# Optimization experiments

Hardware: AMD Instinct MI355X
Metric: run time of the kernel (lower is better)

The kernel has to match this reference:

```python
import math
import jax, jax.numpy as jnp
from jax import lax
import numpy as np

D_MODEL = 4096
BATCH = 32
SEQ = 256
DEPTH = 4
DEC_BATCH = 2
DEC_SEQ = 4096
PAST_LEN = 512

GRID_W = 64
HEAD_DIM = 128
ATTN_WIDTH = D_MODEL // 2
N_HEADS = ATTN_WIDTH // HEAD_DIM
N_KV_HEADS = N_HEADS // 4
KV_WIDTH = N_KV_HEADS * HEAD_DIM
SSM_WIDTH = D_MODEL // 4
SSM_GROUP = 16
N_SSM_GROUPS = SSM_WIDTH // SSM_GROUP
SSM_STATE = 64
FFT_WIDTH = D_MODEL // 4
N_FFT_GROUPS = 4
FFT_GROUP = FFT_WIDTH // N_FFT_GROUPS
MIX_WIDTH = ATTN_WIDTH + SSM_WIDTH + FFT_WIDTH
IN_SIZES = (ATTN_WIDTH, KV_WIDTH, KV_WIDTH, ATTN_WIDTH, SSM_WIDTH, SSM_WIDTH, FFT_WIDTH, FFT_WIDTH)
IN_WIDTH = 2 * ATTN_WIDTH + 2 * KV_WIDTH + 2 * SSM_WIDTH + 2 * FFT_WIDTH
Q_BLOCK = 128
ROPE_THETA = 10000.0
ROPE_PAIRS = HEAD_DIM // 4
NORM_EPS = 1e-6


def rms_norm(x, g):
    xf = x.astype(jnp.float32)
    y = xf * lax.rsqrt(jnp.mean(xf * xf, axis=-1, keepdims=True) + NORM_EPS)
    return (y * g.astype(jnp.float32)).astype(x.dtype)


def grid_angles(n_tokens):
    rows = n_tokens // GRID_W
    row = jnp.repeat(jnp.arange(rows, dtype=jnp.float32), GRID_W)
    col = jnp.tile(jnp.arange(GRID_W, dtype=jnp.float32), rows)
    inv = ROPE_THETA ** (-jnp.arange(ROPE_PAIRS, dtype=jnp.float32) / ROPE_PAIRS)
    return row[:, None] * inv[None, :], col[:, None] * inv[None, :]


def rope_1d(x, ang):
    r = ang.shape[-1]
    x1, x2 = x[..., :r], x[..., r:]
    cos = jnp.cos(ang)[None, :, None, :]
    sin = jnp.sin(ang)[None, :, None, :]
    return jnp.concatenate([x1 * cos - x2 * sin, x1 * sin + x2 * cos], axis=-1)


def axial_rope(x, row_ang, col_ang):
    half = HEAD_DIM // 2
    xf = x.astype(jnp.float32)
    out = jnp.concatenate([rope_1d(xf[..., :half], row_ang), rope_1d(xf[..., half:], col_ang)], axis=-1)
    return out.astype(x.dtype)


def blocked_attention(q, k, v):
    bsz, lq = q.shape[0], q.shape[1]
    nb = lq // Q_BLOCK
    grp = N_HEADS // N_KV_HEADS
    qb = q.reshape(bsz, nb, Q_BLOCK, N_KV_HEADS, grp, HEAD_DIM).transpose(1, 0, 2, 3, 4, 5)
    scale = HEAD_DIM ** -0.5

    def one_block(qblk):
        s = jnp.einsum('bqkgd,bskd->bkgqs', qblk, k, preferred_element_type=jnp.float32) * scale
        p = jax.nn.softmax(s, axis=-1)
        return jnp.einsum('bkgqs,bskd->bqkgd', p.astype(v.dtype), v)

    o = lax.map(one_block, qb)
    return o.transpose(1, 0, 2, 3, 4, 5).reshape(bsz, lq, N_HEADS * HEAD_DIM)


def zoh(lam_re, lam_im, log_step, b_re, b_im):
    lr = lam_re.astype(jnp.float32)
    li = lam_im.astype(jnp.float32)
    dt = jnp.exp(log_step.astype(jnp.float32))[:, None]
    mag = jnp.exp(lr * dt)
    ang = li * dt
    ab_re, ab_im = mag * jnp.cos(ang), mag * jnp.sin(ang)
    nr, ni = ab_re - 1.0, ab_im
    den = lr * lr + li * li
    f_re = (nr * lr + ni * li) / den
    f_im = (ni * lr - nr * li) / den
    br, bi = b_re.astype(jnp.float32), b_im.astype(jnp.float32)
    bb_re = f_re[..., None] * br - f_im[..., None] * bi
    bb_im = f_re[..., None] * bi + f_im[..., None] * br
    return ab_re, ab_im, bb_re, bb_im


def linrec_combine(e1, e2):
    a1r, a1i, b1r, b1i = e1
    a2r, a2i, b2r, b2i = e2
    return (a2r * a1r - a2i * a1i,
            a2r * a1i + a2i * a1r,
            a2r * b1r - a2i * b1i + b2r,
            a2r * b1i + a2i * b1r + b2i)


def ssm_direction(u, lam_re, lam_im, log_step, b_re, b_im, c_re, c_im, h0_re, h0_im, reverse):
    ab_re, ab_im, bb_re, bb_im = zoh(lam_re, lam_im, log_step, b_re, b_im)
    if reverse:
        u = jnp.flip(u, axis=1)
    bu_re = jnp.einsum('blgc,gpc->blgp', u, bb_re)
    bu_im = jnp.einsum('blgc,gpc->blgp', u, bb_im)
    a_re = jnp.broadcast_to(ab_re, bu_re.shape)
    a_im = jnp.broadcast_to(ab_im, bu_im.shape)
    cum_r, cum_i, s_r, s_i = lax.associative_scan(linrec_combine, (a_re, a_im, bu_re, bu_im), axis=1)
    h0r = h0_re.astype(jnp.float32)[:, None]
    h0i = h0_im.astype(jnp.float32)[:, None]
    h_r = cum_r * h0r - cum_i * h0i + s_r
    h_i = cum_r * h0i + cum_i * h0r + s_i
    y = (jnp.einsum('blgp,gcp->blgc', h_r, c_re.astype(jnp.float32))
         - jnp.einsum('blgp,gcp->blgc', h_i, c_im.astype(jnp.float32)))
    if reverse:
        y = jnp.flip(y, axis=1)
    return y, h_r[:, -1], h_i[:, -1]


def ssm_branch(u, p, h0):
    bsz, length = u.shape[0], u.shape[1]
    uf = u.astype(jnp.float32).reshape(bsz, length, N_SSM_GROUPS, SSM_GROUP)
    y_f, fr, fi = ssm_direction(uf, p['lam_re'][0], p['lam_im'][0], p['log_step'][0], p['b_re'][0], p['b_im'][0],
                                p['c_re'][0], p['c_im'][0], h0[0][0], h0[0][1], False)
    y_b, br, bi = ssm_direction(uf, p['lam_re'][1], p['lam_im'][1], p['log_step'][1], p['b_re'][1], p['b_im'][1],
                                p['c_re'][1], p['c_im'][1], h0[1][0], h0[1][1], True)
    y = ((y_f + y_b).reshape(bsz, length, SSM_WIDTH)
         + p['d_skip'].astype(jnp.float32) * uf.reshape(bsz, length, SSM_WIDTH))
    z = y.astype(u.dtype) @ p['w_glu']
    a, g = jnp.split(z, 2, axis=-1)
    return a * jax.nn.sigmoid(g), ((fr, fi), (br, bi))


def fourier_branch(f, w_fft):
    bsz, length = f.shape[0], f.shape[1]
    fg = f.astype(jnp.float32).reshape(bsz, length, N_FFT_GROUPS, FFT_GROUP)
    mixed = jnp.real(jnp.fft.fft2(fg, axes=(1, 3), norm='ortho'))
    return mixed.reshape(bsz, length, FFT_WIDTH).astype(f.dtype) @ w_fft


def modulated_input(x, cvec, p):
    mod = jax.nn.silu(cvec) @ p['w_mod'] + p['b_mod']
    shift, scale, gate = jnp.split(mod[:, None, :], 3, axis=-1)
    h = rms_norm(x, p['norm_g']) * (1 + scale) + shift
    return h @ p['w_in'], gate


def split_proj(proj):
    idx = np.cumsum(IN_SIZES)[:-1].tolist()
    return jnp.split(proj, idx, axis=-1)


def mixer_layer(x, cvec, p, ctx_k=None, ctx_v=None, h0=None, angles=None):
    bsz, length = x.shape[0], x.shape[1]
    proj, gate = modulated_input(x, cvec, p)
    q, k, v, g_attn, u, g_ssm, f, g_fft = split_proj(proj)
    q = rms_norm(q.reshape(bsz, length, N_HEADS, HEAD_DIM), p['q_norm'])
    k = rms_norm(k.reshape(bsz, length, N_KV_HEADS, HEAD_DIM), p['k_norm'])
    v = v.reshape(bsz, length, N_KV_HEADS, HEAD_DIM)
    if angles is None:
        keys, vals = k, v
        zeros = jnp.zeros((bsz, N_SSM_GROUPS, SSM_STATE), jnp.float32)
        h0 = ((zeros, zeros), (zeros, zeros))
    else:
        q = axial_rope(q, angles[0], angles[1])
        k = axial_rope(k, angles[0], angles[1])
        keys = jnp.concatenate([ctx_k.astype(k.dtype), k], axis=1)
        vals = jnp.concatenate([ctx_v.astype(v.dtype), v], axis=1)
    attn = blocked_attention(q, keys, vals) * jax.nn.silu(g_attn)
    ssm, finals = ssm_branch(u, p, h0)
    ssm = ssm * jax.nn.silu(g_ssm)
    four = fourier_branch(f, p['w_fft']) * jax.nn.silu(g_fft)
    out = jnp.concatenate([attn, ssm.astype(attn.dtype), four.astype(attn.dtype)], axis=-1) @ p['w_out']
    return x + gate * out, k, v, finals


def layer_params(l, norm_g, w_mod, b_mod, w_in, q_norm, k_norm, lam_re, lam_im, log_step,
                 b_re, b_im, c_re, c_im, d_skip, w_glu, w_fft, w_out):
    return dict(norm_g=norm_g[l], w_mod=w_mod[l], b_mod=b_mod[l], w_in=w_in[l],
                q_norm=q_norm[l], k_norm=k_norm[l], lam_re=lam_re[l], lam_im=lam_im[l],
                log_step=log_step[l], b_re=b_re[l], b_im=b_im[l], c_re=c_re[l], c_im=c_im[l],
                d_skip=d_skip[l], w_glu=w_glu[l], w_fft=w_fft[l], w_out=w_out[l])


def setup_inputs(seed: int = 0) -> dict:
    key = jax.random.key(seed)
    ks = jax.random.split(key, 32)
    f32 = jnp.float32

    def nrm(k, shape, s):
        return s * jax.random.normal(k, shape, f32)

    n_idx = jnp.arange(SSM_STATE, dtype=f32)
    ssm_shape = (DEPTH, 2, N_SSM_GROUPS, SSM_STATE)
    state_shape = (DEC_BATCH, DEPTH, N_SSM_GROUPS, SSM_STATE)
    kv_shape = (DEC_BATCH, DEPTH, PAST_LEN, N_KV_HEADS, HEAD_DIM)
    return {
        'x_prompt': nrm(ks[0], (BATCH, SEQ, D_MODEL), 1.0),
        'x_sample': nrm(ks[1], (DEC_BATCH, DEC_SEQ, D_MODEL), 1.0),
        'cache_k': nrm(ks[2], kv_shape, 1.0),
        'cache_v': nrm(ks[3], kv_shape, 1.0),
        'state_fwd_re': nrm(ks[4], state_shape, 0.5),
        'state_fwd_im': nrm(ks[5], state_shape, 0.5),
        'state_bwd_re': nrm(ks[6], state_shape, 0.5),
        'state_bwd_im': nrm(ks[7], state_shape, 0.5),
        'c': nrm(ks[8], (DEC_BATCH, D_MODEL), 1.0),
        'c_ctx': nrm(ks[9], (D_MODEL,), 1.0),
        'norm_g': 1.0 + nrm(ks[10], (DEPTH, D_MODEL), 0.02),
        'w_mod': nrm(ks[11], (DEPTH, D_MODEL, 3 * D_MODEL), 0.5 * D_MODEL ** -0.5),
        'b_mod': nrm(ks[12], (DEPTH, 3 * D_MODEL), 0.01),
        'w_in': nrm(ks[13], (DEPTH, D_MODEL, IN_WIDTH), D_MODEL ** -0.5),
        'q_norm': 1.0 + nrm(ks[14], (DEPTH, HEAD_DIM), 0.02),
        'k_norm': 1.0 + nrm(ks[15], (DEPTH, HEAD_DIM), 0.02),
        'lam_re': -0.5 + nrm(ks[16], ssm_shape, 0.01),
        'lam_im': math.pi * n_idx + nrm(ks[17], ssm_shape, 0.01),
        'log_step': jax.random.uniform(ks[18], (DEPTH, 2, N_SSM_GROUPS), f32,
                                       minval=math.log(1e-3), maxval=math.log(1e-1)),
        'b_re': nrm(ks[19], (DEPTH, 2, N_SSM_GROUPS, SSM_STATE, SSM_GROUP), (2 * SSM_GROUP) ** -0.5),
        'b_im': nrm(ks[20], (DEPTH, 2, N_SSM_GROUPS, SSM_STATE, SSM_GROUP), (2 * SSM_GROUP) ** -0.5),
        'c_re': nrm(ks[21], (DEPTH, 2, N_SSM_GROUPS, SSM_GROUP, SSM_STATE), (2 * SSM_STATE) ** -0.5),
# ... rest of the reference not shown
```

## Files before the change

kernel.hip:

```cpp
#include <hip/hip_runtime.h>
#include <cstdio>
#include <cstdint>

#ifndef MK_ONE_LAUNCH
#define MK_ONE_LAUNCH 1
#endif

#ifndef GEMM1_ALIGN
#define GEMM1_ALIGN true
#endif
#ifndef DUP_MASK
#define DUP_MASK 0
#endif
#define DUP(k) for (int rep_ = 0; rep_ < (((DUP_MASK) >> (k)) & 1) + 1; ++rep_)
#define LAS __attribute__((address_space(3)))
#define GAS __attribute__((address_space(1)))
typedef unsigned short bf16;
typedef unsigned v4u __attribute__((ext_vector_type(4)));
typedef unsigned v2u __attribute__((ext_vector_type(2)));
typedef float f32x4 __attribute__((ext_vector_type(4)));
typedef float f32x2 __attribute__((ext_vector_type(2)));
typedef short bf16x8 __attribute__((ext_vector_type(8)));
typedef short s16x4 __attribute__((ext_vector_type(4)));
typedef float f32x16 __attribute__((ext_vector_type(16)));
// ... 29 lines not shown
constexpr size_t WS_P = 1350 * MiB;
constexpr size_t WS_WFP = 1386 * MiB;
constexpr int PK = 1152; constexpr size_t ZPART = (size_t)1 << 22;
constexpr size_t WS_DELTA = 1414 * MiB;
constexpr size_t WS_XBF = 1542 * MiB;
constexpr size_t WS_XBF2 = 1702 * MiB;
constexpr size_t WS_KC = 1670 * MiB;
constexpr size_t WS_VC = 1686 * MiB;
constexpr size_t WS_DELTA2 = 1830 * MiB;
constexpr size_t WS_END = 1958 * MiB;
constexpr int CW_BAR = 4096;

constexpr int LDS_BYTES = 147456;
constexpr int MISC_OFF = 143360;
constexpr int NWAVES = 8;

#define LDS_WAIT() asm volatile("s_waitcnt lgkmcnt(0)" ::: "memory")
#define VM_WAIT() asm volatile("s_waitcnt vmcnt(0)" ::: "memory")
#define RLX_AGENT __ATOMIC_RELAXED, __HIP_MEMORY_SCOPE_AGENT

__device__ __forceinline__ int tid_of(int wv) { int t = wv * 64 + (int)__builtin_amdgcn_mbcnt_hi(~0u, __builtin_amdgcn_mbcnt_lo(~0u, 0u)); asm volatile("" : "+v"(t)); return t; }
__device__ __forceinline__ unsigned cvt_pk_bf16(float lo, float hi) { unsigned r; asm volatile("v_cvt_pk_bf16_f32 %0, %1, %2" : "=v"(r) : "v"(lo), "v"(hi)); return r; }
__device__ __forceinline__ float bf_lo(unsigned w) { return __uint_as_float(w << 16); }
__device__ __forceinline__ float bf_hi(unsigned w) { return __uint_as_float(w & 0xffff0000u); }
__device__ __forceinline__ float silu_f(float x) { return x * __builtin_amdgcn_rcpf(1.0f + __expf(-x)); }
__device__ __forceinline__ float sigmoid_f(float x) { return __builtin_amdgcn_rcpf(1.0f + __expf(-x)); }
__device__ __forceinline__ float shflx(float v, int lane, int o) { return __int_as_float(__builtin_amdgcn_ds_bpermute((lane ^ o) << 2, __float_as_int(v))); }
__device__ __forceinline__ float wave_sum(float v, int lane) {
#pragma unroll
    for (int o = 1; o < 64; o <<= 1) v += shflx(v, lane, o);
    return v;
}

namespace pg8 {
constexpr int BM = 256, BK = 64, HALF = 128, HTB = HALF * BK * 2, STAGE_BYTES = 8 * HTB, NXCD = 8, WGM = 8;
__host__ __device__ __forceinline__ int lds_byte(int r, int c) { const int st = (r >> 4) * 2 + (c >> 5), rr = r & 15, cc = c & 31, ob = rr * 64 + cc * 2; return st * 1024 + (ob ^ (((ob >> 9) & 1) << 5)); }
__host__ __device__ __forceinline__ void stage_rc(int b, int& R, int& C) { const int st = b / 1024, sb = b % 1024, swz = sb ^ (((sb >> 9) & 1) << 5); R = (st >> 1) * 16 + swz / 64; C = (st & 1) * 32 + (swz % 64) / 2; }
__host__ __device__ __forceinline__ int perm32(int rho) { const int n = rho >> 4, i = rho & 15; return 8 * (i >> 2) + 4 * n + (i & 3); }

struct Unit { const char* a; const char* b; char* c; int ldc; int pm, pn, z, kt; };

struct GemmOrder {
    int nM, nN, nwg, G, c, kt; const char* A; const char* B; size_t atile, btile;
    __device__ void init(int M, int N, int G_, int c_, const void* A_, int lda, const void* B_, int ldb, int K) { kt = K / BK; nM = M / BM; nN = N / BM; nwg = nM * nN; G = G_; c = c_; A = (const char*)A_; B = (const char*)B_; atile = (size_t)BM * lda * 2; btile = (size_t)BM * ldb * 2; }
    __device__ bool next(int i, Unit& u) const {
        const long L = (long)i * G + c; if (L >= nwg) return false;
        int wgid = (int)L; const int xcd = wgid % NXCD; { const int q = nwg / NXCD, r = nwg % NXCD, off = wgid / NXCD; wgid = (xcd < r ? xcd * (q + 1) : r * (q + 1) + (xcd - r) * q) + off; }
        const int nig = WGM * nN, gid = wgid / nig, fm = gid * WGM, gsz = (nM - fm) < WGM ? (nM - fm) : WGM;
        u.pm = fm + ((wgid % nig) % gsz); u.pn = (wgid % nig) / gsz; u.z = 0; u.c = nullptr; u.ldc = 0; u.kt = kt;
        u.a = A + (size_t)u.pm * atile; u.b = B + (size_t)u.pn * btile; return true;
    }
};
template <class O> struct SliceOrder { O g; int i0, cnt; __device__ bool next(int i, Unit& u) const { if (i >= cnt) return false; return g.next(i0 + i, u); } };
struct OneUnit { Unit u0; __device__ bool next(int i, Unit& u) const { if (i != 0) return false; u = u0; return true; } };

template <class Epi, class Sched, bool ALIGN_EPI = true>
__device__ __forceinline__ void gemm_phase(LAS unsigned char* lds, const int wv, const int lda, const int ldb, const Sched& S, const Epi& E) {
    const int tid = tid_of(wv);
    const int wid = __builtin_amdgcn_readfirstlane(tid >> 6), lane = tid & 63, wr = wid >> 2, wc = wid & 3, fr = lane & 15, fq = lane >> 4;
    unsigned voffA[2], voffB[2];
#pragma unroll
    for (int i = 0; i < 2; ++i) { int R, C; stage_rc(tid * 16 + i * 8192, R, C); const int Rb = Epi::PERM ? ((R & ~31) + perm32(R & 31)) : R;
        voffA[i] = (unsigned)(R * lda + C) * 2u; voffB[i] = (unsigned)(Rb * ldb + C) * 2u; }
    (void)fr; (void)fq;
    const size_t kstep = (size_t)(BK * 2);
    const unsigned hstepA = (unsigned)HALF * lda * 2u, hstepB = (unsigned)HALF * ldb * 2u;
    const unsigned ldsw = (unsigned)wid * 1024u;
    const int aoff = lds_byte(wr * 64 + fr, fq * 8), boff = lds_byte(wc * 32 + fr, fq * 8);
#define PG8_SA(b, h) (((b) * 2 + (h)) * HTB)
#define PG8_SB(b, h) ((4 + (b) * 2 + (h)) * HTB)
#define PG8_STAGE(bufoff, gbase, voff) do { _Pragma("unroll") for (int _i = 0; _i < 2; ++_i) \
        __builtin_amdgcn_global_load_lds((const unsigned*)((const char*)(gbase) + (voff)[_i]), (LAS unsigned*)(lds + (bufoff) + ldsw + _i * 8192), 16, 0, 0); } while (0)
#define PG8_LDA(dst, b, h) do { _Pragma("unroll") for (int m = 0; m < 4; ++m) _Pragma("unroll") for (int k = 0; k < 2; ++k) dst[m][k] = *(const LAS bf16x8*)(lds + PG8_SA(b, h) + aoff + m * 2048 + k * 1024); } while (0)
#define PG8_LDB(dst, b, h) do { _Pragma("unroll") for (int n = 0; n < 2; ++n) _Pragma("unroll") for (int k = 0; k < 2; ++k) dst[n][k] = *(const LAS bf16x8*)(lds + PG8_SB(b, h) + boff + n * 2048 + k * 1024); } while (0)
#define PG8_MMA(ai, bj, At, Bt) do { __builtin_amdgcn_s_setprio(1); _Pragma("unroll") for (int m = 0; m < 4; ++m) _Pragma("unroll") for (int n = 0; n < 2; ++n) _Pragma("unroll") for (int k = 0; k < 2; ++k) \
        acc[ai][bj][m][n] = __builtin_amdgcn_mfma_f32_16x16x32_bf16(Bt[n][k], At[m][k], acc[ai][bj][m][n], 0, 0, 0); __builtin_amdgcn_s_setprio(0); } while (0)
#define PG8_WAIT_V(n) asm volatile("s_waitcnt vmcnt(" #n ")" ::: "memory")
#define PG8_WAIT_L(n) asm volatile("s_waitcnt lgkmcnt(" #n ")" ::: "memory")
#define PG8_BAR __builtin_amdgcn_s_barrier()
#define PG8_SCHED __builtin_amdgcn_sched_barrier(0)
    int ui = 0, nt;
    const char* cA; const char* cB;
    { Unit u0; if (!S.next(0, u0)) return; cA = u0.a; cB = u0.b; nt = u0.kt; }
    f32x4 acc[2][2][4][2];
#pragma unroll
    for (int a = 0; a < 2; ++a)
#pragma unroll
        for (int b = 0; b < 2; ++b)
#pragma unroll
            for (int m = 0; m < 4; ++m)
#pragma unroll
                for (int n = 0; n < 2; ++n) acc[a][b][m][n] = (f32x4){0.f, 0.f, 0.f, 0.f};
    bf16x8 At[4][2], B0[2][2], B1[2][2];
    PG8_STAGE(PG8_SB(0, 0), cB, voffB); PG8_STAGE(PG8_SB(0, 1), cB + hstepB, voffB); PG8_STAGE(PG8_SA(0, 0), cA, voffA); PG8_STAGE(PG8_SA(0, 1), cA + hstepA, voffA);
    if (wr == 1) PG8_BAR;
    PG8_WAIT_V(2); PG8_BAR;
    PG8_STAGE(PG8_SB(1, 0), cB + kstep, voffB); PG8_STAGE(PG8_SA(1, 0), cA + kstep, voffA); PG8_STAGE(PG8_SB(1, 1), cB + hstepB + kstep, voffB);
    PG8_WAIT_V(6); PG8_BAR;
    for (;;) {
        bool has_next; const char* nA; const char* nB; int nnt;
        { Unit nx; has_next = S.next(ui + 1, nx); nA = has_next ? nx.a : cA; nB = has_next ? nx.b : cB; nnt = has_next ? nx.kt : nt; }
        for (int t = 0; t < nt; t += 2) {
            const bool last = (t == nt - 2);
            const char* a1 = cA + (size_t)(t + 1) * kstep;
            const char* a2 = last ? nA : cA + (size_t)(t + 2) * kstep; const char* b2 = last ? nB : cB + (size_t)(t + 2) * kstep;
            const char* a3 = a2 + kstep; const char* b3 = b2 + kstep;
// ... 37 lines not shown
}

struct EpiProj {
    static constexpr bool PERM = true;
    bf16* proj; bf16* a2;
    __device__ __forceinline__ void operator()(const f32x4 (&acc)[2][2][4][2], const Unit& u, int wr, int wc, int fr, int fq) const {
        const int pn = u.pn; const bool gate = (pn >= 12 && pn < 20) || (pn >= 24 && pn < 28) || (pn >= 32); const bool isu = (pn >= 20 && pn < 24);
        const int row0 = u.pm * BM + wr * 64 + fr, col0 = pn * BM + wc * 32 + 8 * fq;
#pragma unroll
        for (int ai = 0; ai < 2; ++ai)
#pragma unroll
            for (int m = 0; m < 4; ++m) { const int row = row0 + ai * HALF + m * 16;
#pragma unroll
                for (int bj = 0; bj < 2; ++bj) { f32x4 v0 = acc[ai][bj][m][0], v1 = acc[ai][bj][m][1];
                    if (gate) {
#pragma unroll
                        for (int j = 0; j < 4; ++j) { v0[j] = silu_f(v0[j]); v1[j] = silu_f(v1[j]); } }
                    v4u w; w.x = cvt_pk_bf16(v0[0], v0[1]); w.y = cvt_pk_bf16(v0[2], v0[3]); w.z = cvt_pk_bf16(v1[0], v1[1]); w.w = cvt_pk_bf16(v1[2], v1[3]);
                    const int col = col0 + bj * HALF;
                    bf16* dst;
                    if (isu) { const int g = (col - OFF_U) >> 4, c0 = col & 15; dst = a2 + ((size_t)(g * 1024 + (row >> 4)) * 512 + (row & 15) * 16 + c0); }
                    else dst = proj + (size_t)row * INW + col;
                    *(v4u*)dst = w; } }
    }
};
struct EpiBf16 {
    static constexpr bool PERM = true;
    float scale;
    __device__ __forceinline__ void operator()(const f32x4 (&acc)[2][2][4][2], const Unit& u, int wr, int wc, int fr, int fq) const {
        bf16* base = (bf16*)u.c; const int ldc = u.ldc; const int row0 = wr * 64 + fr, col0 = wc * 32 + 8 * fq;
#pragma unroll
        for (int ai = 0; ai < 2; ++ai)
#pragma unroll
            for (int m = 0; m < 4; ++m) { bf16* rowp = base + (size_t)(row0 + ai * HALF + m * 16) * ldc + col0;
#pragma unroll
                for (int bj = 0; bj < 2; ++bj) { const f32x4 v0 = acc[ai][bj][m][0] * scale, v1 = acc[ai][bj][m][1] * scale;
                    v4u w; w.x = cvt_pk_bf16(v0[0], v0[1]); w.y = cvt_pk_bf16(v0[2], v0[3]); w.z = cvt_pk_bf16(v1[0], v1[1]); w.w = cvt_pk_bf16(v1[2], v1[3]);
                    *(v4u*)(rowp + bj * HALF) = w; } }
    }
};
struct EpiBf16X {
    static constexpr bool PERM = true;
    float scale; int aoff, boff;
    __device__ __forceinline__ void operator()(const f32x4 (&acc)[2][2][4][2], const Unit& u, int wr, int wc, int fr, int fq) const {
        bf16* base = (bf16*)u.c; const int ldc = u.ldc; const int row0 = wr * 64 + fr, col0 = wc * 32 + 8 * fq;
#pragma unroll
        for (int ai = 0; ai < 2; ++ai)
#pragma unroll
            for (int m = 0; m < 4; ++m) { bf16* rowp = base + (ai * aoff + (row0 + m * 16) * ldc + col0);
#pragma unroll
                for (int bj = 0; bj < 2; ++bj) { const f32x4 v0 = acc[ai][bj][m][0] * scale, v1 = acc[ai][bj][m][1] * scale;
                    v4u w; w.x = cvt_pk_bf16(v0[0], v0[1]); w.y = cvt_pk_bf16(v0[2], v0[3]); w.z = cvt_pk_bf16(v1[0], v1[1]); w.w = cvt_pk_bf16(v1[2], v1[3]);
                    *(v4u*)(rowp + bj * boff) = w; } }
    }
};
struct EpiF32 {
    static constexpr bool PERM = false;
    __device__ __forceinline__ void operator()(const f32x4 (&acc)[2][2][4][2], const Unit& u, int wr, int wc, int fr, int fq) const {
        float* base = (float*)u.c; const int ldc = u.ldc; const int row0 = wr * 64 + fr, col0 = wc * 32 + 4 * fq;
#pragma unroll
        for (int ai = 0; ai < 2; ++ai)
#pragma unroll
            for (int m = 0; m < 4; ++m) { float* rowp = base + (size_t)(row0 + ai * HALF + m * 16) * ldc + col0;
#pragma unroll
                for (int bj = 0; bj < 2; ++bj)
#pragma unroll
                    for (int n = 0; n < 2; ++n) *(f32x4*)(rowp + bj * HALF + n * 16) = acc[ai][bj][m][n]; }
    }
};
struct EpiLdsS {
    static constexpr bool PERM = true;
    LAS unsigned char* lds;
    __device__ __forceinline__ void operator()(const f32x4 (&acc)[2][2][4][2], const Unit& u, int wr, int wc, int fr, int fq) const {
        asm volatile("s_waitcnt vmcnt(0)" ::: "memory"); __builtin_amdgcn_s_barrier();
        const int row0 = wr * 64 + fr, ch0 = wc * 4 + fq; (void)u;
#pragma unroll
        for (int ai = 0; ai < 2; ++ai)
#pragma unroll
            for (int m = 0; m < 4; ++m) { const int r = row0 + ai * HALF + m * 16;
#pragma unroll
                for (int bj = 0; bj < 2; ++bj) { const f32x4 v0 = acc[ai][bj][m][0], v1 = acc[ai][bj][m][1];
                    v4u w; w.x = cvt_pk_bf16(v0[0], v0[1]); w.y = cvt_pk_bf16(v0[2], v0[3]); w.z = cvt_pk_bf16(v1[0], v1[1]); w.w = cvt_pk_bf16(v1[2], v1[3]);
                    *(LAS v4u*)(lds + r * 512 + (((ch0 + bj * 16) ^ fr) << 4)) = w; } }
    }
};
struct EpiSsmY {
    static constexpr bool PERM = true;
    bf16* yssm;
    __device__ __forceinline__ void operator()(const f32x4 (&acc)[2][2][4][2], const Unit& u, int wr, int wc, int fr, int fq) const {
        const int row0 = u.z + wr * 64 + fr, col0 = wc * 32 + 8 * fq, g = u.pn;
#pragma unroll
        for (int ai = 0; ai < 2; ++ai)
#pragma unroll
            for (int m = 0; m < 4; ++m) { const int chunk = row0 + ai * HALF + m * 16;
#pragma unroll
                for (int bj = 0; bj < 2; ++bj) { const f32x4 v0 = acc[ai][bj][m][0], v1 = acc[ai][bj][m][1];
                    v4u w; w.x = cvt_pk_bf16(v0[0], v0[1]); w.y = cvt_pk_bf16(v0[2], v0[3]); w.z = cvt_pk_bf16(v1[0], v1[1]); w.w = cvt_pk_bf16(v1[2], v1[3]);
                    const int col = col0 + bj * HALF, i = col >> 4, c0 = col & 15;
                    *(v4u*)(yssm + (size_t)(chunk * 16 + i) * 1024 + g * 16 + c0) = w; } }
    }
};
struct EpiGlu {
    static constexpr bool PERM = true;
    const bf16* proj; bf16* mix;
    __device__ __forceinline__ void operator()(const f32x4 (&acc)[2][2][4][2], const Unit& u, int wr, int wc, int fr, int fq) const {
        const int row0 = u.pm * BM + wr * 64 + fr, col0 = u.pn * HALF + wc * 32 + 8 * fq;
// ... 589 lines not shown
    if (lat) {
#pragma unroll
        for (int i = 0; i < 16; ++i) { const f32x4 nr = ar * er - ai * ei + sr[i], ni = ar * ei + ai * er + si[i]; er = nr; ei = ni; }
        T[(blk * 32 + sub) * 2] = er; T[(blk * 32 + sub) * 2 + 1] = ei;
        __syncthreads();
        if (tid < 32) { const int b = mt - 2; const size_t si0 = (((size_t)b * 4 + l) * 64 + g) * 64 + p0;
            f32x4 cr = *(const f32x4*)(A->in[dir ? I_SBR : I_SFR] + si0), ci = *(const f32x4*)(A->in[dir ? I_SBI : I_SFI] + si0);
            f32x4 qr = ar, qi = ai;
#pragma unroll
            for (int k = 0; k < 4; ++k) { const f32x4 t = qr * qr - qi * qi; qi = 2.f * qr * qi; qr = t; }
#pragma unroll 1
            for (int jb = 0; jb < 16; ++jb) { const int bb = dir ? 15 - jb : jb; EB[(bb * 32 + sub) * 2] = cr; EB[(bb * 32 + sub) * 2 + 1] = ci;
                const f32x4 tr = T[(bb * 32 + sub) * 2], ti = T[(bb * 32 + sub) * 2 + 1];
                const f32x4 nr = qr * cr - qi * ci + tr, ni = qr * ci + qi * cr + ti; cr = nr; ci = ni; } }
        __syncthreads();
        er = EB[(blk * 32 + sub) * 2]; ei = EB[(blk * 32 + sub) * 2 + 1];
    }
#pragma unroll
    for (int i = 0; i < 16; ++i) { const int row = rb + (dir ? 15 - i : i);
        v2u wr, wi; wr.x = cvt_pk_bf16(er.x, er.y); wr.y = cvt_pk_bf16(er.z, er.w); wi.x = cvt_pk_bf16(ei.x, ei.y); wi.y = cvt_pk_bf16(ei.z, ei.w);
        *(v2u*)(A2 + (size_t)row * 512 + ecol) = wr; *(v2u*)(A2 + (size_t)row * 512 + ecol + 64) = wi;
        const f32x4 nr = ar * er - ai * ei + sr[i], ni = ar * ei + ai * er + si[i]; er = nr; ei = ni; }
    if (!lat) { const int b = mt * 16 + blk; const size_t oi = (((size_t)b * 4 + l) * 64 + g) * 64 + p0;
        *(f32x4*)(A->out + (dir ? OUT_BRE : OUT_FRE) + oi) = er; *(f32x4*)(A->out + (dir ? OUT_BIM : OUT_FIM) + oi) = ei; }
}
__device__ __forceinline__ void ssm_step1(KAP A, int l, int un, LAS unsigned char* lds, int wv) {
    const int g = un >> 2, mt = un & 3, lg = l * 64 + g;
    pg8::OneUnit S1; S1.u0.a = (const char*)(A->ws + WS_A2) + ((size_t)g * 1024 + mt * 256) * 512 * 2; S1.u0.b = (const char*)(A->ws + WS_PMAT) + (size_t)lg * 256 * 256 * 2;
    S1.u0.c = nullptr; S1.u0.ldc = 0; S1.u0.pm = mt; S1.u0.pn = g; S1.u0.z = 0; S1.u0.kt = 4;
    pg8::EpiLdsS E{lds}; pg8::gemm_phase<pg8::EpiLdsS, pg8::OneUnit>(lds, wv, 512, 256, S1, E);
}
__device__ __forceinline__ void ssm_step2(KAP A, int l, int un, LAS unsigned char* lds, int wv) {
    const int g = un >> 2, mt = un & 3; const int tid = tid_of(wv); ssm_scan(A, l, g, mt, tid, lds);
}
__device__ __forceinline__ void ssm_step3(KAP A, int l, int un, LAS unsigned char* lds, int wv) {
    const int g = un >> 2, mt = un & 3, lg = l * 64 + g;
    pg8::OneUnit S2; S2.u0.a = (const char*)(A->ws + WS_A2) + ((size_t)g * 1024 + mt * 256) * 512 * 2; S2.u0.b = (const char*)(A->ws + WS_KG) + (size_t)lg * 256 * 512 * 2;
    S2.u0.c = nullptr; S2.u0.ldc = 0; S2.u0.pm = mt; S2.u0.pn = g; S2.u0.z = mt * 256; S2.u0.kt = 8;
    pg8::EpiSsmY E{(bf16*)(A->ws + WS_YSSM)}; pg8::gemm_phase<pg8::EpiSsmY, pg8::OneUnit>(lds, wv, 512, 512, S2, E);
}

struct Fft1Order {
    int G, c; const char* D1; const char* proj; char* zl; char* zc;
    __device__ bool next(int i, pg8::Unit& u) const { const int L = i * G + c; if (L >= 256) return false;
        const int g = L & 3, tt = L >> 2;
        int kt4 = 4; asm volatile("" : "+s"(kt4)); u.kt = kt4;
        u.a = D1; u.b = proj + ((size_t)tt * 256 * INW + OFF_F + g * 256) * 2; u.pm = 0; u.pn = tt; u.z = g;
        if (tt < 32) { u.c = zc + ((size_t)((tt * 4 + g) * 128) * 256) * 2; u.ldc = 256; }
        else { const int b = (tt - 32) >> 4, t0 = ((tt - 32) & 15) * 256; u.c = zl + ((size_t)((b * 4 + g) * 128) * 4096 + t0) * 2; u.ldc = 4096; }
        return true; }
};
struct Fft2LOrder {
    int G, c; const char* D2; const char* z; char* P;
    __device__ bool next(int i, pg8::Unit& u) const { const int L = i * G + c; if (L >= 128) return false;
        const int nt = L & 3, part = (L >> 2) & 1, mt = L >> 3;
        u.kt = 64; u.a = D2 + ((size_t)mt * 256 * 8192 + part * 4096) * 2; u.b = z + (part * ZPART + (size_t)nt * 256 * 4096) * 2; u.pm = mt; u.pn = nt; u.z = part;
        u.c = P + (((size_t)NCTX + (nt >> 1) * 4096 + mt * 256) * PK + (nt & 1) * 512 + part * 128) * 2; u.ldc = PK; return true; }
};
struct Fft2COrder {
    int G, c; const char* D2; const char* z; char* P;
    __device__ bool next(int i, pg8::Unit& u) const { const int L = i * G + c; if (L >= 128) return false;
        const int nt = L & 1, part = (L >> 1) & 1, b = L >> 2;
        u.kt = 4; u.a = D2 + (size_t)part * 256 * 2; u.b = z + (part * ZPART + (size_t)((b * 4 + nt * 2) * 128) * 256) * 2; u.pm = 0; u.pn = nt; u.z = b;
        u.c = P + (((size_t)b * 256) * PK + nt * 512 + part * 128) * 2; u.ldc = PK; return true; }
};
template <int NS, int KS>
__device__ __forceinline__ f32x4 nyq_core(const bf16* arow, size_t lda16, const bf16* bcol, LAS unsigned char* lds, int tid) {
    const int wave = tid >> 6, lane = tid & 63, fq = lane >> 4;
    f32x4 acc[NS];
#pragma unroll
    for (int ns = 0; ns < NS; ++ns) acc[ns] = (f32x4){0.f, 0.f, 0.f, 0.f};
    const int tb = wave * KS * 32 + fq * 8;
#pragma unroll 4
    for (int s2 = 0; s2 < KS; ++s2) { const bf16x8 bv = *(const bf16x8*)(bcol + tb + s2 * 32);
#pragma unroll
        for (int ns = 0; ns < NS; ++ns) { const bf16x8 av = *(const bf16x8*)(arow + ns * lda16 + tb + s2 * 32); acc[ns] = __builtin_amdgcn_mfma_f32_16x16x32_bf16(bv, av, acc[ns], 0, 0, 0); } }
    LAS f32x4* red = (LAS f32x4*)lds;
    __syncthreads();
#pragma unroll
    for (int ns = 0; ns < NS; ++ns) red[(wave * NS + ns) * 64 + lane] = acc[ns];
    __syncthreads();
    f32x4 r = (f32x4){0.f, 0.f, 0.f, 0.f};
    if (tid < NS * 64) {
#pragma unroll
        for (int w = 0; w < 8; ++w) r += red[(w * NS + (tid >> 6)) * 64 + (tid & 63)]; }
    __syncthreads();
    return r;
}
__device__ __forceinline__ void nyq_pass(KAP A, int cA, LAS unsigned char* lds, int wv) {
    const int tid = tid_of(wv); const int fr = tid & 15;
    bf16* P = (bf16*)(A->ws + WS_P);
    {
        const bf16* arow = (const bf16*)(A->ws + WS_D2L) + (size_t)(cA * 32 + fr) * 8192;
        const bf16* bcol = (const bf16*)(A->ws + WS_ZL) + ZPART + (size_t)((fr & 7) * 128) * 4096;
        const f32x4 r = nyq_core<2, 16>(arow, (size_t)16 * 8192, bcol, lds, tid) * (1.0f / 1024.0f);
        const int fq = (tid & 63) >> 4;
        if (tid < 128 && fq < 2) { const int k = cA * 32 + (tid >> 6) * 16 + fr; *(v2u*)(P + ((size_t)NCTX + fq * 4096 + k) * PK + 1024) = (v2u){cvt_pk_bf16(r[0], r[1]), cvt_pk_bf16(r[2], r[3])}; } }
    {
        const int cg = cA & 7, rs = cA >> 3;
        const bf16* arow = (const bf16*)(A->ws + WS_D2C) + (size_t)(rs * 16 + fr) * 512;
        const bf16* bcol = (const bf16*)(A->ws + WS_ZC) + ZPART + (size_t)(((cg * 4 + (fr >> 2)) * 4 + (fr & 3)) * 128) * 256;
        const f32x4 r = nyq_core<1, 1>(arow, 0, bcol, lds, tid) * (1.0f / 256.0f);
        const int fq = (tid & 63) >> 4;
        if (tid < 64) { const int k = rs * 16 + fr, b = cg * 4 + fq; *(v2u*)(P + ((size_t)b * 256 + k) * PK + 1024) = (v2u){cvt_pk_bf16(r[0], r[1]), cvt_pk_bf16(r[2], r[3])}; } }
}

__global__ void __launch_bounds__(NWAVES * 64, 2) hymba_fwd(Args args) {
    extern __shared__ __attribute__((aligned(16))) unsigned char lds_raw[];
    LAS unsigned char* lds = (LAS unsigned char*)lds_raw;
    volatile LAS unsigned* MISC = (volatile LAS unsigned*)(lds + MISC_OFF);
    const int G = gridDim.x, bx = blockIdx.x;
    const int wv = __builtin_amdgcn_readfirstlane(threadIdx.x >> 6);
#define TID_HERE() const int tid = tid_of(wv); const int lane = tid & 63, wave = __builtin_amdgcn_readfirstlane(tid >> 6), gw = bq * NWAVES + wave, NGWq = Gq * NWAVES; (void)lane; (void)gw; (void)NGWq
#define PH_IDS() int Gq = G, bq = bx; asm volatile("" : "+s"(Gq), "+s"(bq))
    for (int u = tid_of(wv); u < (LDS_BYTES - MISC_OFF) / 4; u += NWAVES * 64) ((LAS unsigned*)(lds + MISC_OFF))[u] = 0u;
    __syncthreads();
    int lo, hi; XcdBarrier bar;
    { KA_HERE(); PH_IDS(); lo = ka->ph_lo; hi = ka->ph_hi; unsigned* ctl = (unsigned*)(ka->ws + WS_CTL);
      bar.bar = ctl + CW_BAR; bar.x = 0; bar.st = nullptr;
      if (hi - lo > 1) bar = xcd_barrier_post(ctl + CW_BAR, MISC + 8, tid_of(wv)); }
#define IN(k) (lo <= (k) && (k) < hi)
#define SEAM(k) do { if (IN(k) && IN((k) + 1)) { xcd_barrier(bar, wv); if (((DUP_MASK) >> 12) & 1) xcd_barrier(bar, wv); } } while (0)

    if (IN(0)) DUP(0) { KA_HERE(); PH_IDS(); p0_prologue(ka, lds, Gq, bq, wv); }
    SEAM(0);

    for (int l = 0; l < DEPTH; ++l) for (int lrep_ = 0; lrep_ < 1 + (((DUP_MASK) >> 19) & 1); ++lrep_) {
        const int pb = 1 + 6 * l;
        if (IN(pb)) DUP(1) { KA_HERE(); PH_IDS(); TID_HERE(); pa_norm(ka, l, bq, Gq, tid, lds);
        }
        SEAM(pb);
        if (IN(pb + 1)) DUP(2) {
            KA_HERE(); PH_IDS(); unsigned char* ws = ka->ws;
            pg8::GemmOrder S; S.init(NTOK, INW, Gq, bq, ws + WS_H, DM, ws + WS_WIN + (size_t)l * INW * DM * 2, DM, DM);
            pg8::EpiProj E{(bf16*)(ws + WS_PROJ), (bf16*)(ws + WS_A2)};
            pg8::gemm_phase<pg8::EpiProj, pg8::GemmOrder, GEMM1_ALIGN>(lds, wv, DM, DM, S, E);
        }
        SEAM(pb + 1);
        if (IN(pb + 2)) {
            DUP(16) for (int un = bx; un < 256; un += G) { { KA_HERE(); ssm_step1(ka, l, un, lds, wv); } __syncthreads(); { KA_HERE(); ssm_step2(ka, l, un, lds, wv); } __syncthreads(); }
            DUP(14) { KA_HERE(); PH_IDS(); TID_HERE(); kv_prep(ka, l, gw, NGWq, lane); }
            DUP(3) { KA_HERE(); PH_IDS(); unsigned char* ws = ka->ws;
              Fft1Order S{Gq, bq, (const char*)(ws + WS_D1), (const char*)(ws + WS_PROJ), (char*)(ws + WS_ZL), (char*)(ws + WS_ZC)};
              pg8::EpiBf16X E{1.0f, (int)ZPART, 128}; pg8::gemm_phase<pg8::EpiBf16X, Fft1Order>(lds, wv, 256, INW, S, E); }
            wg_global_sync();
            DUP(18) for (int un = bx; un < 256; un += G) { KA_HERE(); ssm_step3(ka, l, un, lds, wv); }
        }
        SEAM(pb + 2);
        if (IN(pb + 3)) {
            if (bx < (G >> 1)) {
                __syncthreads();
                DUP(7) { KA_HERE(); unsigned char* ws = ka->ws; int nAq = G >> 1, cAq = bx; asm volatile("" : "+s"(nAq), "+s"(cAq));
                  Fft2LOrder S{nAq, cAq, (const char*)(ws + WS_D2L), (const char*)(ws + WS_ZL), (char*)(ws + WS_P)};
                  pg8::EpiBf16X E{1.0f / 1024.0f, 128 * PK, 256}; pg8::gemm_phase<pg8::EpiBf16X, Fft2LOrder>(lds, wv, 8192, 4096, S, E); }
                DUP(8) { KA_HERE(); unsigned char* ws = ka->ws; int nAq = G >> 1, cAq = bx; asm volatile("" : "+s"(nAq), "+s"(cAq));
                  Fft2COrder S{nAq, cAq, (const char*)(ws + WS_D2C), (const char*)(ws + WS_ZC), (char*)(ws + WS_P)};
                  pg8::EpiBf16X E{1.0f / 256.0f, 128 * PK, 256}; pg8::gemm_phase<pg8::EpiBf16X, Fft2COrder>(lds, wv, 512, 256, S, E); }
                DUP(8) { KA_HERE(); for (int it = bx; it < 128; it += (G >> 1)) nyq_pass(ka, it, lds, wv); }
                __syncthreads();
            }
            DUP(5) for (int U = bx; U < 512; U += G) {
                KA_HERE(); PH_IDS(); unsigned char* ws = ka->ws; bf16* const PROJ = (bf16*)(ws + WS_PROJ); bf16* const MIX = (bf16*)(ws + WS_MIX);
                const float* qn = ka->in[I_QN] + l * 128; const f32x2* rope = (const f32x2*)(ws + WS_ROPE);
                const int pr = U & 7, idx = U >> 3, b = pr >> 2, kvh = pr & 3, hq = kvh * 4 + (idx >> 4), qb = idx & 15;
                const size_t row0 = (size_t)NCTX + b * 4096 + qb * 256;
                const bf16* ck = (const bf16*)(ws + WS_CK) + ((size_t)(b * 4 + l) * 512) * 512 + kvh * 128;
                const bf16* cv = (const bf16*)(ws + WS_CV) + ((size_t)(b * 4 + l) * 512) * 512 + kvh * 128;
                const bf16* k1 = (const bf16*)(ws + WS_KC) + ((size_t)NCTX + b * 4096) * 512 + kvh * 128; const bf16* v1 = (const bf16*)(ws + WS_VC) + ((size_t)NCTX + b * 4096) * 512 + kvh * 128;
                att::attn_unit(PROJ + row0 * INW + hq * 128, PROJ + row0 * INW + OFF_GA + hq * 128, MIX + row0 * DM + hq * 128,
                               ck, cv, 512, 8, k1, v1, 512, 64, qn, rope, qb * 256, (char*)lds_raw, wv);
            }
            {
                const int nH = G >> 1, hb = bx >= nH ? 1 : 0, cH = bx - hb * nH, Uend = hb ? 512 : 256;
                DUP(6) for (int U = hb * 256 + cH; U < Uend; U += (hb ? G - nH : nH)) {
                    KA_HERE(); unsigned char* ws = ka->ws; bf16* const PROJ = (bf16*)(ws + WS_PROJ); bf16* const MIX = (bf16*)(ws + WS_MIX);
                    const float* qn = ka->in[I_QN] + l * 128;
                    const int xx = U & 7, idx = U >> 3, b = xx * 4 + (idx >> 4), hq = idx & 15, kvh = hq >> 2;
                    const size_t row0 = (size_t)b * 256;
                    const bf16* k1 = (const bf16*)(ws + WS_KC) + row0 * 512 + kvh * 128; const bf16* v1 = (const bf16*)(ws + WS_VC) + row0 * 512 + kvh * 128;
                    att::attn_unit(PROJ + row0 * INW + hq * 128, PROJ + row0 * INW + OFF_GA + hq * 128, MIX + row0 * DM + hq * 128,
                                   k1, v1, 512, 0, k1, v1, 512, 4, qn, nullptr, 0, (char*)lds_raw, wv);
                }
            }
            if (bx >= (G >> 1)) {
                const int nB = G - (G >> 1), cB = bx - (G >> 1);
                __syncthreads();
                DUP(9) { KA_HERE(); unsigned char* ws = ka->ws; int nBq = nB, cBq = cB; asm volatile("" : "+s"(nBq), "+s"(cBq));
                  pg8::GemmOrder S; S.init(NTOK, 2048, nBq, cBq, ws + WS_YSSM, 1024, ws + WS_WGLU + (size_t)l * 2048 * 1024 * 2, 1024, 1024);
                  pg8::EpiGlu E{(const bf16*)(ws + WS_PROJ), (bf16*)(ws + WS_MIX)}; pg8::gemm_phase<pg8::EpiGlu, pg8::GemmOrder>(lds, wv, 1024, 1024, S, E); }
            }
        }
        SEAM(pb + 3);
        if (IN(pb + 4)) {
            DUP(10) { KA_HERE(); PH_IDS(); unsigned char* ws = ka->ws;
              pg8::GemmOrder S; S.init(NTOK, 1024, Gq, bq, ws + WS_P, PK, ws + WS_WFP + (size_t)l * 1024 * PK * 2, PK, PK);
              pg8::EpiFftW E{(const bf16*)(ws + WS_PROJ), (bf16*)(ws + WS_MIX)}; pg8::gemm_phase<pg8::EpiFftW, pg8::GemmOrder>(lds, wv, PK, PK, S, E); }
        }
        SEAM(pb + 4);
        if (IN(pb + 5)) DUP(11) {
            KA_HERE(); PH_IDS(); unsigned char* ws = ka->ws;
            pg8::GemmOrder S; S.init(NTOK, DM, Gq, bq, ws + WS_MIX, DM, ws + WS_WOUT + (size_t)l * DM * DM * 2, DM, DM);
            pg8::EpiOut E{(bf16*)(ws + ((l & 1) ? WS_DELTA2 : WS_DELTA)), (const float*)(ws + WS_MOD) + (size_t)l * 3 * 12288};
            if (((DUP_MASK) >> 13) & 1) {
                { pg8::SliceOrder<pg8::GemmOrder> S2{S, 0, 2}; pg8::gemm_phase<pg8::EpiOut, pg8::SliceOrder<pg8::GemmOrder>, GEMM1_ALIGN>(lds, wv, DM, DM, S2, E); }
                xcd_barrier(bar, wv);
                { pg8::SliceOrder<pg8::GemmOrder> S2{S, 2, 1000}; pg8::gemm_phase<pg8::EpiOut, pg8::SliceOrder<pg8::GemmOrder>, GEMM1_ALIGN>(lds, wv, DM, DM, S2, E); }
            } else
            pg8::gemm_phase<pg8::EpiOut, pg8::GemmOrder, GEMM1_ALIGN>(lds, wv, DM, DM, S, E);
        }
        SEAM(pb + 5);
    }
    if (IN(25)) DUP(15) { KA_HERE(); PH_IDS(); TID_HERE(); final_norm(ka, gw, NGWq, lane); }
#undef IN
#undef SEAM
}

extern "C" void kernel_launch(void* const* d_in, const int* in_sizes, int n_in, void* d_out, int out_size, void* d_ws, size_t ws_size, hipStream_t stream) {
    static int grid = 0;
    if (grid == 0) {
        if (n_in != 28 || ws_size < WS_END || out_size != 102760448) { fprintf(stderr, "kernel_launch: unexpected shapes (n_in %d, out %d, ws %zu)\n", n_in, out_size, ws_size); grid = -1; return; }
        int dev = 0, cus = 0, per_cu = 0;
        if (hipGetDevice(&dev) != hipSuccess || hipDeviceGetAttribute(&cus, hipDeviceAttributeMultiprocessorCount, dev) != hipSuccess) { grid = -1; return; }
        if (hipFuncSetAttribute((const void*)hymba_fwd, hipFuncAttributeMaxDynamicSharedMemorySize, LDS_BYTES) != hipSuccess) { fprintf(stderr, "kernel_launch: hipFuncSetAttribute failed\n"); grid = -1; return; }
        if (hipOccupancyMaxActiveBlocksPerMultiprocessor(&per_cu, (const void*)hymba_fwd, NWAVES * 64, LDS_BYTES) != hipSuccess || per_cu < 1)
            fprintf(stderr, "kernel_launch: occupancy query reports %d workgroups per CU\n", per_cu);
        (void)hipGetLastError();
        grid = cus;
    }
    if (grid < 0) return;
    (void)hipMemsetAsync((char*)d_ws + WS_CTL, 0, CTL_ZERO_BYTES, stream);
    Args a{};
    for (int i = 0; i < 28; ++i) a.in[i] = (const float*)d_in[i];
    a.out = (float*)d_out; a.ws = (unsigned char*)d_ws;
#if MK_ONE_LAUNCH == 2
    a.ph_lo = 0; a.ph_hi = 1;
    hipLaunchKernelGGL(hymba_fwd, dim3(grid), dim3(NWAVES * 64), LDS_BYTES, stream, a);
    a.ph_lo = 0; a.ph_hi = 26;
    hipLaunchKernelGGL(hymba_fwd, dim3(grid), dim3(NWAVES * 64), LDS_BYTES, stream, a);
#elif MK_ONE_LAUNCH
    a.ph_lo = 0; a.ph_hi = 26;
    hipLaunchKernelGGL(hymba_fwd, dim3(grid), dim3(NWAVES * 64), LDS_BYTES, stream, a);
#else
// ... 6 lines not shown
```

Measured before the change: 9.140 ms.

## Exploit Hermitian symmetry in FFT second stage and rebalance GLU work split

The second DFT GEMM over the long latent axis now computes only half the output rows (64 units instead of 128). A new epilogue writes each computed row and also its conjugate-mirrored row, flipping the sign of the imaginary half. The self-conjugate middle row (index 2048) is filled by a separate wave-reduction pass. The freed workgroups take a share of the GLU GEMM tiles through a new strided unit-range scheduler, which rebalances work across the phase. This roughly halves one large GEMM but adds scattered mirrored stores and a more intricate partition, with a risk of subtle indexing errors.

```diff
diff --git a/kernel.hip b/kernel.hip
--- a/kernel.hip
+++ b/kernel.hip
@@ -105,6 +105,7 @@
     }
 };
 template <class O> struct SliceOrder { O g; int i0, cnt; __device__ bool next(int i, Unit& u) const { if (i >= cnt) return false; return g.next(i0 + i, u); } };
+template <class O> struct UnitRange { O g; int first, stride, end; __device__ bool next(int i, Unit& u) const { const int L = first + i * stride; if (L >= end) return false; return g.next(L, u); } };
 struct OneUnit { Unit u0; __device__ bool next(int i, Unit& u) const { if (i != 0) return false; u = u0; return true; } };
 
 template <class Epi, class Sched, bool ALIGN_EPI = true>
@@ -248,6 +249,22 @@
                 for (int bj = 0; bj < 2; ++bj) { const f32x4 v0 = acc[ai][bj][m][0] * scale, v1 = acc[ai][bj][m][1] * scale;
                     v4u w; w.x = cvt_pk_bf16(v0[0], v0[1]); w.y = cvt_pk_bf16(v0[2], v0[3]); w.z = cvt_pk_bf16(v1[0], v1[1]); w.w = cvt_pk_bf16(v1[2], v1[3]);
                     *(v4u*)(rowp + bj * boff) = w; } }
+    }
+};
+struct EpiFft2Sym {
+    static constexpr bool PERM = true;
+    float scale;
+    __device__ __forceinline__ void operator()(const f32x4 (&acc)[2][2][4][2], const Unit& u, int wr, int wc, int fr, int fq) const {
+        bf16* base = (bf16*)u.c; const int ldc = u.ldc, mt = u.pm; const unsigned flip = u.z ? 0x80008000u : 0u; const int row0 = wr * 64 + fr, col0 = wc * 32 + 8 * fq;
+#pragma unroll
+        for (int ai = 0; ai < 2; ++ai)
+#pragma unroll
+            for (int m = 0; m < 4; ++m) { const int r = row0 + ai * HALF + m * 16; bf16* rowp = base + (r * ldc + col0); bf16* rowm = base + ((4096 - 512 * mt - r) * ldc + col0); const bool mir = (mt | r) != 0;
+#pragma unroll
+                for (int bj = 0; bj < 2; ++bj) { const f32x4 v0 = acc[ai][bj][m][0] * scale, v1 = acc[ai][bj][m][1] * scale;
+                    v4u w; w.x = cvt_pk_bf16(v0[0], v0[1]); w.y = cvt_pk_bf16(v0[2], v0[3]); w.z = cvt_pk_bf16(v1[0], v1[1]); w.w = cvt_pk_bf16(v1[2], v1[3]);
+                    *(v4u*)(rowp + bj * 256) = w;
+                    if (mir) { w.x ^= flip; w.y ^= flip; w.z ^= flip; w.w ^= flip; *(v4u*)(rowm + bj * 256) = w; } } }
     }
 };
 struct EpiF32 {
@@ -943,7 +960,7 @@
 };
 struct Fft2LOrder {
     int G, c; const char* D2; const char* z; char* P;
-    __device__ bool next(int i, pg8::Unit& u) const { const int L = i * G + c; if (L >= 128) return false;
+    __device__ bool next(int i, pg8::Unit& u) const { const int L = i * G + c; if (L >= 64) return false;
         const int nt = L & 3, part = (L >> 2) & 1, mt = L >> 3;
         u.kt = 64; u.a = D2 + ((size_t)mt * 256 * 8192 + part * 4096) * 2; u.b = z + (part * ZPART + (size_t)nt * 256 * 4096) * 2; u.pm = mt; u.pn = nt; u.z = part;
         u.c = P + (((size_t)NCTX + (nt >> 1) * 4096 + mt * 256) * PK + (nt & 1) * 512 + part * 128) * 2; u.ldc = PK; return true; }
@@ -994,6 +1011,19 @@
         const f32x4 r = nyq_core<1, 1>(arow, 0, bcol, lds, tid) * (1.0f / 256.0f);
         const int fq = (tid & 63) >> 4;
         if (tid < 64) { const int k = rs * 16 + fr, b = cg * 4 + fq; *(v2u*)(P + ((size_t)b * 256 + k) * PK + 1024) = (v2u){cvt_pk_bf16(r[0], r[1]), cvt_pk_bf16(r[2], r[3])}; } }
+}
+__device__ __forceinline__ void fft_row2048(KAP A, int c2, int n2, int wv) {
+    const int tid = tid_of(wv); const int lane = tid & 63, wave = __builtin_amdgcn_readfirstlane(tid >> 6);
+    bf16* P = (bf16*)(A->ws + WS_P);
+    for (int n = c2 * NWAVES + wave; n < 1024; n += n2 * NWAVES) {
+        const v4u* zr = (const v4u*)((const bf16*)(A->ws + WS_ZL) + (size_t)n * 4096); float s = 0.f;
+#pragma unroll
+        for (int j = 0; j < 8; ++j) { const v4u w = zr[j * 64 + lane];
+            s += (bf_lo(w.x) - bf_hi(w.x)) + (bf_lo(w.y) - bf_hi(w.y)) + (bf_lo(w.z) - bf_hi(w.z)) + (bf_lo(w.w) - bf_hi(w.w)); }
+        s = wave_sum(s, lane) * (1.0f / 1024.0f);
+        if (lane == 0) { const int bg = n >> 7, m = n & 127; bf16* row = P + ((size_t)NCTX + (bg >> 2) * 4096 + 2048) * PK + (bg & 3) * 256 + m;
+            row[0] = (bf16)(cvt_pk_bf16(s, 0.f) & 0xffffu); row[128] = (bf16)0; }
+    }
 }
 
 __global__ void __launch_bounds__(NWAVES * 64, 2) hymba_fwd(Args args) {
@@ -1041,13 +1071,17 @@
         if (IN(pb + 3)) {
             if (bx < (G >> 1)) {
                 __syncthreads();
-                DUP(7) { KA_HERE(); unsigned char* ws = ka->ws; int nAq = G >> 1, cAq = bx; asm volatile("" : "+s"(nAq), "+s"(cAq));
-                  Fft2LOrder S{nAq, cAq, (const char*)(ws + WS_D2L), (const char*)(ws + WS_ZL), (char*)(ws + WS_P)};
-                  pg8::EpiBf16X E{1.0f / 1024.0f, 128 * PK, 256}; pg8::gemm_phase<pg8::EpiBf16X, Fft2LOrder>(lds, wv, 8192, 4096, S, E); }
-                DUP(8) { KA_HERE(); unsigned char* ws = ka->ws; int nAq = G >> 1, cAq = bx; asm volatile("" : "+s"(nAq), "+s"(cAq));
-                  Fft2COrder S{nAq, cAq, (const char*)(ws + WS_D2C), (const char*)(ws + WS_ZC), (char*)(ws + WS_P)};
-                  pg8::EpiBf16X E{1.0f / 256.0f, 128 * PK, 256}; pg8::gemm_phase<pg8::EpiBf16X, Fft2COrder>(lds, wv, 512, 256, S, E); }
-                DUP(8) { KA_HERE(); for (int it = bx; it < 128; it += (G >> 1)) nyq_pass(ka, it, lds, wv); }
+                const int n1 = G >> 2;
+                if (bx < n1) {
+                  DUP(7) { KA_HERE(); unsigned char* ws = ka->ws; int nAq = n1, cAq = bx; asm volatile("" : "+s"(nAq), "+s"(cAq));
+                    Fft2LOrder S{nAq, cAq, (const char*)(ws + WS_D2L), (const char*)(ws + WS_ZL), (char*)(ws + WS_P)};
+                    pg8::EpiFft2Sym E{1.0f / 1024.0f}; pg8::gemm_phase<pg8::EpiFft2Sym, Fft2LOrder>(lds, wv, 8192, 4096, S, E); }
+                } else {
+                  DUP(8) { KA_HERE(); unsigned char* ws = ka->ws; int nAq = (G >> 1) - n1, cAq = bx - n1; asm volatile("" : "+s"(nAq), "+s"(cAq));
+                    Fft2COrder S{nAq, cAq, (const char*)(ws + WS_D2C), (const char*)(ws + WS_ZC), (char*)(ws + WS_P)};
+                    pg8::EpiBf16X E{1.0f / 256.0f, 128 * PK, 256}; pg8::gemm_phase<pg8::EpiBf16X, Fft2COrder>(lds, wv, 512, 256, S, E); }
+                  DUP(8) { KA_HERE(); for (int it = bx - n1; it < 128; it += (G >> 1) - n1) nyq_pass(ka, it, lds, wv); fft_row2048(ka, bx - n1, (G >> 1) - n1, wv); }
+                }
                 __syncthreads();
             }
             DUP(5) for (int U = bx; U < 512; U += G) {
@@ -1073,12 +1107,12 @@
                                    k1, v1, 512, 0, k1, v1, 512, 4, qn, nullptr, 0, (char*)lds_raw, wv);
                 }
             }
-            if (bx >= (G >> 1)) {
-                const int nB = G - (G >> 1), cB = bx - (G >> 1);
+            if (bx >= (G >> 2)) {
+                const int hb = bx >= (G >> 1) ? 1 : 0; int first = hb ? bx - (G >> 1) : 384 + bx - (G >> 2), stride = hb ? G - (G >> 1) : (G >> 1) - (G >> 2), end = hb ? 384 : 512;
                 __syncthreads();
-                DUP(9) { KA_HERE(); unsigned char* ws = ka->ws; int nBq = nB, cBq = cB; asm volatile("" : "+s"(nBq), "+s"(cBq));
-                  pg8::GemmOrder S; S.init(NTOK, 2048, nBq, cBq, ws + WS_YSSM, 1024, ws + WS_WGLU + (size_t)l * 2048 * 1024 * 2, 1024, 1024);
-                  pg8::EpiGlu E{(const bf16*)(ws + WS_PROJ), (bf16*)(ws + WS_MIX)}; pg8::gemm_phase<pg8::EpiGlu, pg8::GemmOrder>(lds, wv, 1024, 1024, S, E); }
+                DUP(9) { KA_HERE(); unsigned char* ws = ka->ws; asm volatile("" : "+s"(first), "+s"(stride), "+s"(end));
+                  pg8::UnitRange<pg8::GemmOrder> S; S.g.init(NTOK, 2048, 1, 0, ws + WS_YSSM, 1024, ws + WS_WGLU + (size_t)l * 2048 * 1024 * 2, 1024, 1024); S.first = first; S.stride = stride; S.end = end;
+                  pg8::EpiGlu E{(const bf16*)(ws + WS_PROJ), (bf16*)(ws + WS_MIX)}; pg8::gemm_phase<pg8::EpiGlu, pg8::UnitRange<pg8::GemmOrder>>(lds, wv, 1024, 1024, S, E); }
             }
         }
         SEAM(pb + 3);
```

New measurement: 9.082 ms. Within noise of the previous version (-0.6%).
